# Performance work log

Hardware: AMD Instinct MI355X
Metric: run time of the kernel (lower is better)

The kernel has to match this reference:

```python
"""One hybrid decoder layer: parallel Mamba-2 SSD and stick-breaking attention branches merged by per-channel sigmoid gates (Griffin-style), followed by a causal ConvFFN.

Inputs : x (BATCH, SEQ, D_MODEL) float32 plus per-layer parameters stacked on a leading DEPTH axis.
Output : (BATCH, SEQ, D_MODEL).

Layer:
  u   = RMSNorm(x)
  P   = u @ w_in  -> [z | x_ssm, B, C | dt | q | k | v | gate logits]
  y1  = W_ssm_out( GroupRMSNorm( SSD(conv(x_ssm,B,C), dt) * silu(z) ) )
  y2  = W_att_out( StickBreaking(QKnorm(q), QKnorm(k), v) )
  x   = x + W_o( sigmoid(g1) * y1 + sigmoid(g2) * y2 )
  x   = x + W_down( silu(dwconv3(u2 W_a)) * (u2 W_b) ),  u2 = RMSNorm(x)
"""
import math
import jax, jax.numpy as jnp
from jax import lax
import numpy as np

D_MODEL = 2048
BATCH = 2
SEQ = 4096
DEPTH = 1

SSM_EXPAND = 2
D_INNER = SSM_EXPAND * D_MODEL
SSM_HEAD_DIM = 64
SSM_HEADS = D_INNER // SSM_HEAD_DIM
SSM_GROUPS = 8
SSM_HEADS_PER_GROUP = SSM_HEADS // SSM_GROUPS
SSM_STATE = 128
SSM_CONV = 4
SSM_CONV_DIM = D_INNER + 2 * SSM_GROUPS * SSM_STATE
CHUNK = 128
SB_HEADS = 16
SB_HEAD_DIM = 128
SB_WIDTH = SB_HEADS * SB_HEAD_DIM
Q_BLOCK = 128
N_BRANCHES = 2
FFN_DIM = 5632
FFN_CONV = 3
EPS = 1e-6

_SPLIT_SIZES = [D_INNER, SSM_CONV_DIM, SSM_HEADS, SB_WIDTH, SB_WIDTH, SB_WIDTH, N_BRANCHES * D_MODEL]
D_IN_PROJ = sum(_SPLIT_SIZES)
SPLIT_IDX = [int(v) for v in np.cumsum(_SPLIT_SIZES)[:-1]]


def rms_norm(x, w):
    xf = x.astype(jnp.float32)
    y = xf * lax.rsqrt(jnp.mean(xf * xf, axis=-1, keepdims=True) + EPS)
    return (y * w.astype(jnp.float32)).astype(x.dtype)


def causal_dwconv(x, w, b):
    K = w.shape[0]
    S = x.shape[1]
    xp = jnp.pad(x, ((0, 0), (K - 1, 0), (0, 0)))
    y = b
    for k in range(K):
        y = y + w[k] * xp[:, k:k + S, :]
    return y


def ssd_chunked(x, dt, a_neg, Bm, Cm):
    """Mamba-2 SSD, chunked form.
    x (b,l,h,p), dt (b,l,h), a_neg (h), Bm/Cm (b,l,g,n) -> y (b,l,h,p)."""
    b, l, h, p = x.shape
    G, E, N = SSM_GROUPS, SSM_HEADS_PER_GROUP, SSM_STATE
    nc = l // CHUNK
    dtype = x.dtype
    xc = x.reshape(b, nc, CHUNK, G, E, p)
    dtc = dt.reshape(b, nc, CHUNK, G, E)
    Bc = Bm.reshape(b, nc, CHUNK, G, N)
    Cc = Cm.reshape(b, nc, CHUNK, G, N)
    a = dtc.astype(jnp.float32) * a_neg.reshape(G, E).astype(jnp.float32)
    a = jnp.moveaxis(a, 2, -1)
    acs = jnp.cumsum(a, axis=-1)
    idx = jnp.arange(CHUNK)
    causal = idx[:, None] >= idx[None, :]
    seg = acs[..., :, None] - acs[..., None, :]
    Lmat = jnp.exp(jnp.where(causal, seg, -jnp.inf)).astype(dtype)
    xdt = xc * dtc[..., None]
    cb = jnp.einsum('bcqgn,bcsgn->bcgqs', Cc, Bc)
    y_diag = jnp.einsum('bcgqs,bcgeqs,bcsgep->bcqgep', cb, Lmat, xdt)
    decay_states = jnp.exp(acs[..., -1:] - acs).astype(dtype)
    states = jnp.einsum('bcsgn,bcges,bcsgep->bcgepn', Bc, decay_states, xdt)
    chunk_decay = jnp.exp(acs[..., -1]).astype(dtype)

    def step(hstate, inp):
        s_c, d_c = inp
        return hstate * d_c[..., None, None] + s_c, hstate

    h0 = jnp.zeros((b, G, E, p, N), dtype)
    _, prev = lax.scan(step, h0, (jnp.moveaxis(states, 1, 0), jnp.moveaxis(chunk_decay, 1, 0)))
    prev = jnp.moveaxis(prev, 0, 1)
    y_off = jnp.einsum('bcqgn,bcgepn,bcgeq->bcqgep', Cc, prev, jnp.exp(acs).astype(dtype))
    return (y_diag + y_off).reshape(b, l, h, p)


def stick_breaking_attention(q, k, v):
    """q,k,v (b,h,S,d). A[t,s] = sigmoid(z_ts) * prod_{s<j<t} (1 - sigmoid(z_tj)), s < t."""
    b, h, S, d = q.shape
    nb = S // Q_BLOCK
    scale = 1.0 / math.sqrt(d)
    key_pos = jnp.arange(S)

    def block(i):
        start = i * Q_BLOCK
        qb = lax.dynamic_slice_in_dim(q, start, Q_BLOCK, axis=2)
        z = jnp.einsum('bhqd,bhkd->bhqk', qb, k).astype(jnp.float32) * scale
        q_pos = start + jnp.arange(Q_BLOCK)
        mask = key_pos[None, :] < q_pos[:, None]
        log_beta = jax.nn.log_sigmoid(z)
        log_keep = jnp.where(mask, jax.nn.log_sigmoid(-z), 0.0)
        later = lax.cumsum(log_keep, axis=log_keep.ndim - 1, reverse=True) - log_keep
        att = jnp.where(mask, jnp.exp(log_beta + later), 0.0)
        return jnp.einsum('bhqk,bhkd->bhqd', att.astype(v.dtype), v)

    out = lax.map(block, jnp.arange(nb))
    return jnp.moveaxis(out, 0, 2).reshape(b, h, S, d)


def setup_inputs(seed: int = 0) -> dict:
    key = jax.random.key(seed)
    ks = jax.random.split(key, 24)
    f32 = jnp.float32
    L = DEPTH

    def nrm(k, shape, scale):
        return jax.random.normal(k, shape, f32) * scale

    x = jax.random.normal(ks[0], (BATCH, SEQ, D_MODEL), f32)
    norm1_w = 1.0 + nrm(ks[1], (L, D_MODEL), 0.01)
    w_in = nrm(ks[2], (L, D_MODEL, D_IN_PROJ), D_MODEL ** -0.5)
    conv_ssm_w = nrm(ks[3], (L, SSM_CONV, SSM_CONV_DIM), SSM_CONV ** -0.5)
    conv_ssm_b = nrm(ks[4], (L, SSM_CONV_DIM), 0.01)
    dt0 = jnp.exp(jax.random.uniform(ks[5], (L, SSM_HEADS), f32, math.log(1e-3), math.log(1e-1)))
    dt_bias = dt0 + jnp.log(-jnp.expm1(-dt0))
    a_log = jnp.log(jax.random.uniform(ks[6], (L, SSM_HEADS), f32, 1.0, 16.0))
    d_skip = 1.0 + nrm(ks[7], (L, SSM_HEADS), 0.01)
    ssm_norm_w = 1.0 + nrm(ks[8], (L, D_INNER), 0.01)
    q_norm_w = 1.0 + nrm(ks[9], (L, SB_HEAD_DIM), 0.01)
    k_norm_w = 1.0 + nrm(ks[10], (L, SB_HEAD_DIM), 0.01)
    gate_b = nrm(ks[11], (L, N_BRANCHES * D_MODEL), 0.01)
    w_ssm_out = nrm(ks[12], (L, D_INNER, D_MODEL), D_INNER ** -0.5)
    w_att_out = nrm(ks[13], (L, SB_WIDTH, D_MODEL), SB_WIDTH ** -0.5)
    w_o = nrm(ks[14], (L, D_MODEL, D_MODEL), D_MODEL ** -0.5)
    norm2_w = 1.0 + nrm(ks[15], (L, D_MODEL), 0.01)
    w_up = nrm(ks[16], (L, D_MODEL, 2 * FFN_DIM), D_MODEL ** -0.5)
    conv_ffn_w = nrm(ks[17], (L, FFN_CONV, FFN_DIM), FFN_CONV ** -0.5)
    conv_ffn_b = nrm(ks[18], (L, FFN_DIM), 0.01)
    w_down = nrm(ks[19], (L, FFN_DIM, D_MODEL), FFN_DIM ** -0.5)
    return {"x": x, "norm1_w": norm1_w, "w_in": w_in, "conv_ssm_w": conv_ssm_w,
            "conv_ssm_b": conv_ssm_b, "dt_bias": dt_bias, "a_log": a_log, "d_skip": d_skip,
            "ssm_norm_w": ssm_norm_w, "q_norm_w": q_norm_w, "k_norm_w": k_norm_w,
            "gate_b": gate_b, "w_ssm_out": w_ssm_out, "w_att_out": w_att_out, "w_o": w_o,
            "norm2_w": norm2_w, "w_up": w_up, "conv_ffn_w": conv_ffn_w,
            "conv_ffn_b": conv_ffn_b, "w_down": w_down}


def reference(x, norm1_w, w_in, conv_ssm_w, conv_ssm_b, dt_bias, a_log, d_skip,
              ssm_norm_w, q_norm_w, k_norm_w, gate_b, w_ssm_out, w_att_out, w_o,
              norm2_w, w_up, conv_ffn_w, conv_ffn_b, w_down):
    b, S, _ = x.shape
    for l in range(DEPTH):
        u = rms_norm(x, norm1_w[l])
        proj = u @ w_in[l]
        z, xbc, dt_raw, q, k, v, gate_logits = jnp.split(proj, SPLIT_IDX, axis=-1)

        xbc = jax.nn.silu(causal_dwconv(xbc, conv_ssm_w[l], conv_ssm_b[l]))
        xs, Bm, Cm = jnp.split(xbc, [D_INNER, D_INNER + SSM_GROUPS * SSM_STATE], axis=-1)
        dt = jax.nn.softplus(dt_raw + dt_bias[l])
        a_neg = -jnp.exp(a_log[l])
        xs_h = xs.reshape(b, S, SSM_HEADS, SSM_HEAD_DIM)
        y = ssd_chunked(xs_h, dt, a_neg,
                        Bm.reshape(b, S, SSM_GROUPS, SSM_STATE),
                        Cm.reshape(b, S, SSM_GROUPS, SSM_STATE))
        y = y + d_skip[l][:, None] * xs_h
        y = y.reshape(b, S, D_INNER) * jax.nn.silu(z)
        y = rms_norm(y.reshape(b, S, SSM_GROUPS, D_INNER // SSM_GROUPS),
                     ssm_norm_w[l].reshape(SSM_GROUPS, D_INNER // SSM_GROUPS)).reshape(b, S, D_INNER)
        y_ssm = y @ w_ssm_out[l]

        qh = rms_norm(q.reshape(b, S, SB_HEADS, SB_HEAD_DIM), q_norm_w[l]).transpose(0, 2, 1, 3)
        kh = rms_norm(k.reshape(b, S, SB_HEADS, SB_HEAD_DIM), k_norm_w[l]).transpose(0, 2, 1, 3)
        vh = v.reshape(b, S, SB_HEADS, SB_HEAD_DIM).transpose(0, 2, 1, 3)
        att = stick_breaking_attention(qh, kh, vh)
        y_att = att.transpose(0, 2, 1, 3).reshape(b, S, SB_WIDTH) @ w_att_out[l]

        gates = jax.nn.sigmoid(gate_logits + gate_b[l]).reshape(b, S, N_BRANCHES, D_MODEL)
        mixed = gates[:, :, 0, :] * y_ssm + gates[:, :, 1, :] * y_att
        x = x + mixed @ w_o[l]

        u2 = rms_norm(x, norm2_w[l])
        up = u2 @ w_up[l]
        a_in, g_in = jnp.split(up, [FFN_DIM], axis=-1)
        a_in = causal_dwconv(a_in, conv_ffn_w[l], conv_ffn_b[l])
        x = x + (jax.nn.silu(a_in) * g_in) @ w_down[l]
    return x
```

## Files before the change

### kernel.hip

```cpp
#include <hip/hip_runtime.h>
#include <hip/hip_cooperative_groups.h>
#include <cstdio>
#include <cstdint>
namespace cg = cooperative_groups;
#ifndef MK_N_LAUNCHES
#define MK_N_LAUNCHES 1
#endif
#include <hip/hip_runtime.h>
#include <cstdio>
#include <cstdint>
namespace pg8 {
#define PG8_LAS __attribute__((address_space(3)))
typedef unsigned short bf16_t;
typedef short bf16x8 __attribute__((ext_vector_type(8)));
typedef float f32x4 __attribute__((ext_vector_type(4)));
typedef unsigned u32x4 __attribute__((ext_vector_type(4)));
constexpr int BM = 256, BK = 64, HALF = 128, HTB = HALF * BK * 2  , STAGE_BYTES = 8 * HTB, NXCD = 8, WGM = 8;

__host__ __device__ __forceinline__ int lds_byte(int r, int c) { const int st = (r >> 4) * 2 + (c >> 5), rr = r & 15, cc = c & 31, ob = rr * 64 + cc * 2; return st * 1024 + (ob ^ (((ob >> 9) & 1) << 5)); }
__host__ __device__ __forceinline__ void stage_rc(int b, int& R, int& C) { const int st = b / 1024, sb = b % 1024, swz = sb ^ (((sb >> 9) & 1) << 5); R = (st >> 1) * 16 + swz / 64; C = (st & 1) * 32 + (swz % 64) / 2; }
__host__ __device__ __forceinline__ int perm32(int rho) { const int n = rho >> 4, i = rho & 15; return 8 * (i >> 2) + 4 * n + (i & 3); }

struct Unit { int pm, pn; };
struct Gemm { const bf16_t* A; const bf16_t* Bt; int M, N, K; };
// ... 203 lines not shown
            PG8_BAR; PG8_WAIT_L(0); PG8_MMA(1, 0, At, B0); PG8_BAR; PG8_SCHED;
            PG8_STAGE(PG8_SB(1, 1), b3 + hstep, voffB);
            PG8_WAIT_V(6); PG8_BAR; PG8_MMA(1, 1, At, B1); PG8_BAR;
            }
        }
        if constexpr (ALIGN_EPI) { if (wr == 0) PG8_BAR; }
        if constexpr (!Epi::AFTER_DRAIN) { E(acc, cur, wr, wc, fr, fq); S.done(cur); }
        if (!has_next) break;
#pragma unroll
        for (int a = 0; a < 2; ++a)
#pragma unroll
            for (int b = 0; b < 2; ++b)
#pragma unroll
                for (int m = 0; m < 4; ++m)
#pragma unroll
                    for (int n = 0; n < 2; ++n) acc[a][b][m][n] = (f32x4){0.f, 0.f, 0.f, 0.f};
        cur = nxt; cA = nA; cB = nB; ++ui;
        if constexpr (ALIGN_EPI) { if (wr == 1) PG8_BAR; }
    }
    PG8_WAIT_V(0);
    if constexpr (!ALIGN_EPI) { if (wr == 0) PG8_BAR; }
    PG8_BAR;
    if constexpr (Epi::AFTER_DRAIN) { E.fused(acc, cur, wr, wc, fr, fq, lds, wid, lane); S.done(cur); }
#undef PG8_SA
#undef PG8_SB
#undef PG8_STAGE
#undef PG8_LDA
#undef PG8_LDB
#undef PG8_MMA
#undef PG8_WAIT_V
#undef PG8_WAIT_L
#undef PG8_BAR
#undef PG8_SCHED
}
}

#define DI __device__ __forceinline__
#define LAS __attribute__((address_space(3)))
typedef unsigned short bf16_t;
typedef short bf16x8 __attribute__((ext_vector_type(8)));
typedef short s16x4 __attribute__((ext_vector_type(4)));
typedef float f32x4 __attribute__((ext_vector_type(4)));
typedef float f32x16 __attribute__((ext_vector_type(16)));
typedef unsigned u32x4 __attribute__((ext_vector_type(4)));
typedef LAS unsigned char* lptr;
constexpr int NTHR = 512, NWAVES = 8;
constexpr int BATCH = 2, SEQ = 4096, DM = 2048, MTOK = BATCH * SEQ;
constexpr int DIN = 4096, NPROJ = 20736;
constexpr int OFF_Z = 0, OFF_XBC = 4096, OFF_Q = 10240, OFF_K = 12288, OFF_V = 14336, OFF_G = 16384, OFF_DT = 20480;
constexpr int FFN = 5632, NUP = 2 * FFN;
constexpr float EPS = 1e-6f;
constexpr size_t MiB = 1u << 20;
constexpr size_t WS_CTL = 0, WS_WIN = 1 * MiB, WS_WSSM = 82 * MiB, WS_WATT = 98 * MiB, WS_WO = 106 * MiB, WS_WUP = 114 * MiB, WS_WDN = 158 * MiB,
                 WS_U = 180 * MiB, WS_Y = 212 * MiB, WS_PROJ = 276 * MiB, WS_SB = 600 * MiB  , WS_END = 618 * MiB;
constexpr size_t WS_ST = WS_WIN  , WS_MIX = WS_WIN  , WS_H = WS_PROJ  ;
constexpr size_t SB_STRIDE = (size_t)(MTOK / 64) * 2 * FFN * 4;
constexpr size_t CTL_ROWSS = 0, CTL_CD = 65536, CTL_BAR = 131072, CTL_BAR_BYTES = 16384;
constexpr int LDS_BYTES = 150 * 1024;

DI unsigned pk2(float lo, float hi) { return pg8::cvt_pk_bf16(lo, hi); }
DI float bflo(unsigned w) { return __uint_as_float(w << 16); }
DI float bfhi(unsigned w) { return __uint_as_float(w & 0xffff0000u); }
DI float bf1(bf16_t h) { return __uint_as_float((unsigned)h << 16); }
DI float wave_sum(float v) {
#pragma unroll
    for (int o = 1; o < 64; o <<= 1) v += __shfl_xor(v, o);
    return v;
}
DI float siluf_(float v) { return v / (1.0f + __expf(-v)); }
DI float softplusf_(float v) { return fmaxf(v, 0.f) + log1pf(__expf(-fabsf(v))); }
#define MFMA32(a, b, c) __builtin_amdgcn_mfma_f32_32x32x16_bf16((a), (b), (c), 0, 0, 0)
DI int crow(int r, int hi) { return (r & 3) + 8 * (r >> 2) + 4 * hi; }
typedef short v4i16_t __attribute__((ext_vector_type(4)));
DI s16x4 trread(lptr p) { return __builtin_bit_cast(s16x4, __builtin_amdgcn_ds_read_tr16_b64_v4i16((LAS v4i16_t*)p)); }
DI bf16x8 trfrag(lptr plo, lptr phi) { const s16x4 a = trread(plo), b = trread(phi); return __builtin_shufflevector(a, b, 0, 1, 2, 3, 4, 5, 6, 7); }
DI int tr_off(int lane, int rs) { const int i = lane & 15; return (i >> 2) * rs + (((lane >> 4) & 1) * 16 + (i & 3) * 4) * 2; }

struct Args { const float* in[20]; float* out; unsigned char* ws; int ph_lo, ph_hi; };

DI void p0_transpose_item(const float* W, int K, int N, bf16_t* WT, LAS float* scr, int item, int lane, int map) {
    const int nblk = N / 32, kb = item / nblk, nb = item % nblk, k0 = 64 * kb, n0 = 32 * nb;
    int d0 = n0;
    if (map == 1) { if (n0 >= 10304) d0 = n0 - 64; else if (n0 >= 10240) d0 = OFF_DT + (n0 - 10240); }
    if (map == 2) { const int g_ = n0 >= FFN, n1 = n0 - g_ * FFN; d0 = 256 * (n1 >> 7) + 128 * g_ + (n1 & 127); }
#pragma unroll 8
    for (int i = 0; i < 32; ++i) { const int kk = 2 * i + (lane >> 5); scr[kk * 33 + (lane & 31)] = W[(size_t)(k0 + kk) * N + n0 + (lane & 31)]; }
    asm volatile("s_waitcnt lgkmcnt(0)" ::: "memory");
    const int c = lane & 7;
#pragma unroll
    for (int j = 0; j < 4; ++j) { const int n = (lane >> 3) + 8 * j; const LAS float* s = scr + (8 * c) * 33 + n;
        u32x4 o; o.x = pk2(s[0 * 33], s[1 * 33]); o.y = pk2(s[2 * 33], s[3 * 33]); o.z = pk2(s[4 * 33], s[5 * 33]); o.w = pk2(s[6 * 33], s[7 * 33]);
        *(u32x4*)(WT + (size_t)(d0 + n) * K + k0 + 8 * c) = o; }
    asm volatile("s_waitcnt lgkmcnt(0)" ::: "memory");
}
DI void p0_prologue(const Args& a, lptr lds, int vcu, int G) {
    const int tid = threadIdx.x, lane = tid & 63, wave = tid >> 6;
    unsigned char* ws = a.ws;
    LAS float* scr = (LAS float*)(lds + wave * 16384);
    const int gw = vcu * NWAVES + wave, NGW = G * NWAVES;
    const int gt = blockIdx.x * NTHR + tid, NGT = G * NTHR;
    for (int i = gt; i < MTOK; i += NGT) ((float*)(ws + WS_CTL + CTL_ROWSS))[i] = 0.f;
    { u32x4* p = (u32x4*)((bf16_t*)(ws + WS_WIN) + (size_t)20544 * DM); const int n16 = 192 * DM * 2 / 16; for (int i = gt; i < n16; i += NGT) p[i] = (u32x4){0u, 0u, 0u, 0u}; }
    constexpr int I_IN = (DM / 64) * (20544 / 32), I_SSM = (DIN / 64) * (DM / 32), I_ATT = (DM / 64) * (DM / 32), I_O = I_ATT, I_UP = (DM / 64) * (NUP / 32), I_DN = (FFN / 64) * (DM / 32);
    constexpr int NITEMS = I_IN + I_SSM + I_ATT + I_O + I_UP + I_DN;
    for (int it = gw; it < NITEMS; it += NGW) {
        int r = it;
        if (r < I_IN)  { p0_transpose_item(a.in[2], DM, 20544, (bf16_t*)(ws + WS_WIN), scr, r, lane, 1); continue; } r -= I_IN;
        if (r < I_SSM) { p0_transpose_item(a.in[12], DIN, DM, (bf16_t*)(ws + WS_WSSM), scr, r, lane, 0); continue; } r -= I_SSM;
        if (r < I_ATT) { p0_transpose_item(a.in[13], DM, DM, (bf16_t*)(ws + WS_WATT), scr, r, lane, 0); continue; } r -= I_ATT;
        if (r < I_O)   { p0_transpose_item(a.in[14], DM, DM, (bf16_t*)(ws + WS_WO), scr, r, lane, 0); continue; } r -= I_O;
        if (r < I_UP)  { p0_transpose_item(a.in[16], DM, NUP, (bf16_t*)(ws + WS_WUP), scr, r, lane, 2); continue; } r -= I_UP;
        p0_transpose_item(a.in[19], FFN, DM, (bf16_t*)(ws + WS_WDN), scr, r, lane, 0);
    }
    const float* x = a.in[0]; const float* nw = a.in[1]; bf16_t* U = (bf16_t*)(ws + WS_U);
    for (int m = gw; m < MTOK; m += NGW) {
        const f32x4* xr = (const f32x4*)(x + (size_t)m * DM) + lane;
        f32x4 v[8]; float s = 0.f;
#pragma unroll
        for (int j = 0; j < 8; ++j) { v[j] = xr[64 * j]; s += (v[j].x * v[j].x + v[j].y * v[j].y) + (v[j].z * v[j].z + v[j].w * v[j].w); }
        const float r = 1.0f / sqrtf(wave_sum(s) * (1.0f / DM) + EPS);
        unsigned long long* o8 = (unsigned long long*)(U + (size_t)m * DM) + lane;
#pragma unroll
        for (int j = 0; j < 8; ++j) { const f32x4 w = ((const f32x4*)nw)[64 * j + lane];
            o8[64 * j] = (unsigned long long)pk2(v[j].x * r * w.x, v[j].y * r * w.y) | ((unsigned long long)pk2(v[j].z * r * w.z, v[j].w * r * w.w) << 32); }
    }
}

template <int NT> DI void conv_load(u32x4 (&raw)[NT + 3], const bf16_t* srow, int seq0, int col, int t0) {
#pragma unroll
    for (int i = 0; i < NT + 3; ++i) { const int t = t0 - 3 + i; const bool ok = (seq0 + t) >= 0; raw[i] = *(const u32x4*)(srow + (ptrdiff_t)(ok ? t : 0) * NPROJ + col); if (!ok) raw[i] = (u32x4){0u, 0u, 0u, 0u}; }
}
template <int NT> DI void conv_compute(const u32x4 (&raw)[NT + 3], int col, const float* cw, const float* cb, int t0, lptr dst, int rs, int dbyte, const LAS float* scale) {
    const int ch = col - OFF_XBC;
    float w[4][8], bs[8], h0[8], h1[8], h2[8];
#pragma unroll
    for (int k = 0; k < 4; ++k) { const f32x4 a = *(const f32x4*)(cw + (size_t)k * 6144 + ch), b = *(const f32x4*)(cw + (size_t)k * 6144 + ch + 4);
        w[k][0] = a.x; w[k][1] = a.y; w[k][2] = a.z; w[k][3] = a.w; w[k][4] = b.x; w[k][5] = b.y; w[k][6] = b.z; w[k][7] = b.w; }
    { const f32x4 a = *(const f32x4*)(cb + ch), b = *(const f32x4*)(cb + ch + 4); bs[0] = a.x; bs[1] = a.y; bs[2] = a.z; bs[3] = a.w; bs[4] = b.x; bs[5] = b.y; bs[6] = b.z; bs[7] = b.w; }
#define CV_UNPACK(dstv, r_) do { dstv[0] = bflo(r_.x); dstv[1] = bfhi(r_.x); dstv[2] = bflo(r_.y); dstv[3] = bfhi(r_.y); dstv[4] = bflo(r_.z); dstv[5] = bfhi(r_.z); dstv[6] = bflo(r_.w); dstv[7] = bfhi(r_.w); } while (0)
    CV_UNPACK(h0, raw[0]); CV_UNPACK(h1, raw[1]); CV_UNPACK(h2, raw[2]);
#pragma unroll
    for (int tt = 0; tt < NT; ++tt) {
        float cur[8], y[8]; CV_UNPACK(cur, raw[3 + tt]);
        const float sc = scale ? scale[t0 + tt] : 1.0f;
#pragma unroll
        for (int j = 0; j < 8; ++j) { const float v = bs[j] + w[0][j] * h0[j] + w[1][j] * h1[j] + w[2][j] * h2[j] + w[3][j] * cur[j]; y[j] = siluf_(v) * sc; h0[j] = h1[j]; h1[j] = h2[j]; h2[j] = cur[j]; }
        u32x4 o; o.x = pk2(y[0], y[1]); o.y = pk2(y[2], y[3]); o.z = pk2(y[4], y[5]); o.w = pk2(y[6], y[7]);
        *(LAS u32x4*)(dst + (t0 + tt) * rs + dbyte) = o;
    }
#undef CV_UNPACK
}

DI void ssd_dt(const Args& a, const bf16_t* srow, int g, LAS float* dtv, LAS float* acs, float* cd_out) {
    const int lane = threadIdx.x & 63, e = threadIdx.x >> 6, head = g * 8 + e;
    const float bias = a.in[5][head], A = -__expf(a.in[6][head]);
    const float d0 = softplusf_(bf1(srow[(size_t)(2 * lane) * NPROJ + OFF_DT + head]) + bias), d1 = softplusf_(bf1(srow[(size_t)(2 * lane + 1) * NPROJ + OFF_DT + head]) + bias);
    const float a0 = d0 * A, a1 = d1 * A; float inc = a0 + a1;
#pragma unroll
    for (int o = 1; o < 64; o <<= 1) { const float t = __shfl_up(inc, o); if (lane >= o) inc += t; }
    dtv[e * 128 + 2 * lane] = d0; dtv[e * 128 + 2 * lane + 1] = d1;
    acs[e * 128 + 2 * lane] = inc - a1; acs[e * 128 + 2 * lane + 1] = inc;
    if (cd_out && lane == 63) cd_out[head] = __expf(inc);
}

DI void ssd_states_unit(const Args& a, lptr lds, int b, int c, int g) {
    int tid_ = threadIdx.x; asm volatile("" : "+v"(tid_));
    const int tid = tid_, lane = tid & 63, wid = __builtin_amdgcn_readfirstlane(tid >> 6), r32 = lane & 31, hi = lane >> 5;
    const bf16_t* proj = (const bf16_t*)(a.ws + WS_PROJ);
    const bf16_t* srow = proj + (size_t)(b * SEQ + c * 128) * NPROJ;
    const int seq0 = c * 128;
    constexpr int RSB = 288, RSX = 544;
    lptr Bn = lds, Xn = lds + 128 * RSB; LAS float* dtv = (LAS float*)(lds + 128 * RSB + 128 * RSX); LAS float* acs = dtv + 1024; LAS float* wsc = acs + 1024;
    float* cd = (float*)(a.ws + WS_CTL + CTL_CD) + (size_t)(b * 32 + c) * 64;
    const int bcol = OFF_XBC + DIN + g * 128 + (tid & 15) * 8, xcc = tid & 31, xtg = tid >> 5;
    u32x4 rawB[11], rawX[11];
    if (tid < 256) conv_load<8>(rawB, srow, seq0, bcol, (tid >> 4) * 8);
    conv_load<8>(rawX, srow, seq0, OFF_XBC + g * 512 + xcc * 8, xtg * 8);
    ssd_dt(a, srow, g, dtv, acs, cd);
    __syncthreads();
    for (int i = tid; i < 1024; i += NTHR) { const int e = i >> 7; wsc[i] = dtv[i] * __expf(acs[e * 128 + 127] - acs[i]); }
    if (tid < 256) conv_compute<8>(rawB, bcol, a.in[3], a.in[4], (tid >> 4) * 8, Bn, RSB, (tid & 15) * 16, nullptr);
    bf16_t* ST = (bf16_t*)(a.ws + WS_ST) + (size_t)((b * 32 + c) * 64 + g * 8) * 8192;
    const int tro_b = tr_off(lane, RSB), tro_x = tr_off(lane, RSX);
    for (int r = 0; r < 2; ++r) {
        __syncthreads();
        conv_compute<8>(rawX, OFF_XBC + g * 512 + r * 256 + xcc * 8, a.in[3], a.in[4], xtg * 8, Xn, RSX, xcc * 16, wsc + (r * 4 + (xcc >> 3)) * 128);
        __syncthreads();
        if (r == 0) conv_load<8>(rawX, srow, seq0, OFF_XBC + g * 512 + 256 + xcc * 8, xtg * 8);
        const int hl = wid >> 1, nh = wid & 1;
        f32x16 acc[2][2];
#pragma unroll
        for (int i = 0; i < 2; ++i)
#pragma unroll
            for (int j = 0; j < 2; ++j)
#pragma unroll
                for (int k = 0; k < 16; ++k) acc[i][j][k] = 0.f;
#pragma unroll 2
        for (int ks = 0; ks < 8; ++ks) {
            const int krow = 16 * ks + 8 * hi;
            bf16x8 af[2], bfr[2];
#pragma unroll
            for (int pb = 0; pb < 2; ++pb) { lptr p = Xn + krow * RSX + (hl * 64 + 32 * pb) * 2 + tro_x; af[pb] = trfrag(p, p + 4 * RSX); }
#pragma unroll
            for (int nb = 0; nb < 2; ++nb) { lptr p = Bn + krow * RSB + (64 * nh + 32 * nb) * 2 + tro_b; bfr[nb] = trfrag(p, p + 4 * RSB); }
#pragma unroll
            for (int pb = 0; pb < 2; ++pb)
#pragma unroll
                for (int nb = 0; nb < 2; ++nb) acc[pb][nb] = MFMA32(af[pb], bfr[nb], acc[pb][nb]);
        }
        bf16_t* dst = ST + (size_t)(r * 4 + hl) * 8192;
#pragma unroll
        for (int pb = 0; pb < 2; ++pb)
#pragma unroll
            for (int nb = 0; nb < 2; ++nb)
#pragma unroll
                for (int i = 0; i < 16; ++i) { const unsigned w = pk2(acc[pb][nb][i], 0.f); dst[(32 * pb + crow(i, hi)) * 128 + 64 * nh + 32 * nb + r32] = (bf16_t)(w & 0xffffu); }
    }
    __syncthreads();
}

DI void attn_unit(const Args& a, lptr lds, int b, int h, int qb) {
    int tid_ = threadIdx.x; asm volatile("" : "+v"(tid_));
    const int tid = tid_, lane = tid & 63, wid = __builtin_amdgcn_readfirstlane(tid >> 6), r32 = lane & 31, hi = lane >> 5;
    const bf16_t* proj = (const bf16_t*)(a.ws + WS_PROJ);
    bf16_t* att = (bf16_t*)(a.ws + WS_U);
    const size_t rowbase = (size_t)b * SEQ; const int q0 = qb * 256;
    constexpr int RSK = 272, RSV = 288;
    lptr Qs = lds, Ks = lds, Vs = lds + 64 * RSK;
    const int dc = tid & 15, rsub = tid >> 4;
    float wn[8];
    { const f32x4 w0 = *(const f32x4*)(a.in[9] + dc * 8), w1 = *(const f32x4*)(a.in[9] + dc * 8 + 4); const float sc = 0.08838834764831845f * 1.4426950408889634f;
// ... 89 lines not shown
            }
            mydone = __all(R < -150.1f);
            if (mydone && lane == 0) flags[wid] = 1;
        }
        __syncthreads();
        { int alld = 1;
#pragma unroll
          for (int w = 0; w < 8; ++w) alld &= flags[w];
          if (alld) break; }
    }
    __syncthreads();
#undef AT_PREFETCH
    bf16_t* orow = att + (rowbase + qw0) * DM + h * 128 + r32;
#pragma unroll
    for (int d0 = 0; d0 < 4; ++d0)
#pragma unroll
        for (int i = 0; i < 16; ++i) { const unsigned w = pk2(o[d0][i], 0.f); orow[(size_t)crow(i, hi) * DM + 32 * d0] = (bf16_t)(w & 0xffffu); }
}

DI void ssd_scan(const Args& a) {
    bf16_t* ST = (bf16_t*)(a.ws + WS_ST); const float* cd = (const float*)(a.ws + WS_CTL + CTL_CD);
    const int NIT = BATCH * 64 * 8192 / 8;
    for (int it = blockIdx.x * NTHR + threadIdx.x; it < NIT; it += gridDim.x * NTHR) {
        const int b = it / (64 * 1024), rem = it % (64 * 1024), head = rem / 1024;
        float run[8];
#pragma unroll
        for (int j = 0; j < 8; ++j) run[j] = 0.f;
        u32x4* p = (u32x4*)(ST + (size_t)b * 32 * 64 * 8192 + (size_t)rem * 8);
        for (int c = 0; c < 32; ++c) {
            const u32x4 v = p[(size_t)c * (64 * 8192 / 8)]; const float d = cd[(b * 32 + c) * 64 + head];
            u32x4 o; o.x = pk2(run[0], run[1]); o.y = pk2(run[2], run[3]); o.z = pk2(run[4], run[5]); o.w = pk2(run[6], run[7]);
            p[(size_t)c * (64 * 8192 / 8)] = o;
            run[0] = run[0] * d + bflo(v.x); run[1] = run[1] * d + bfhi(v.x); run[2] = run[2] * d + bflo(v.y); run[3] = run[3] * d + bfhi(v.y);
            run[4] = run[4] * d + bflo(v.z); run[5] = run[5] * d + bfhi(v.z); run[6] = run[6] * d + bflo(v.w); run[7] = run[7] * d + bfhi(v.w);
        }
    }
}

DI void ssd_out_unit(const Args& a, lptr lds, int b, int c, int g) {
    int tid_ = threadIdx.x; asm volatile("" : "+v"(tid_));
    const int tid = tid_, lane = tid & 63, wid = __builtin_amdgcn_readfirstlane(tid >> 6), r32 = lane & 31, hi = lane >> 5;
    const bf16_t* proj = (const bf16_t*)(a.ws + WS_PROJ);
    const size_t row0 = (size_t)b * SEQ + c * 128;
    const bf16_t* srow = proj + row0 * NPROJ;
    const int seq0 = c * 128;
    constexpr int RSC = 272, RSF = 528, RSX = 288;
    lptr Cn = lds, CBf = lds + 128 * RSC, Bn = CBf + 128 * RSF, Xn = Bn; LAS float* dtv = (LAS float*)(Bn + 128 * RSX); LAS float* acs = dtv + 1024;
    bf16_t* Y = (bf16_t*)(a.ws + WS_Y);
    const int cbcol = OFF_XBC + DIN + (tid < 256 ? 1024 : 0) + g * 128 + (tid & 15) * 8, cbt0 = ((tid & 255) >> 4) * 8;
    const int xcol = OFF_XBC + g * 512 + (tid & 15) * 8, xt0 = (tid >> 4) * 4;
    u32x4 rawCB[11], rawX[7];
    conv_load<8>(rawCB, srow, seq0, cbcol, cbt0);
    conv_load<4>(rawX, srow, seq0, xcol, xt0);
    ssd_dt(a, srow, g, dtv, acs, nullptr);
    conv_compute<8>(rawCB, cbcol, a.in[3], a.in[4], cbt0, tid < 256 ? Cn : Bn, RSC, (tid & 15) * 16, nullptr);
    __syncthreads();
    { const int qbk = wid >> 1;
#pragma unroll
      for (int sbi = 0; sbi < 2; ++sbi) { const int sb = 2 * (wid & 1) + sbi;
        if (sb <= qbk) {
            f32x16 acc;
#pragma unroll
            for (int k = 0; k < 16; ++k) acc[k] = 0.f;
#pragma unroll
            for (int ks = 0; ks < 8; ++ks) { const bf16x8 af = *(const LAS bf16x8*)(Cn + (32 * qbk + r32) * RSC + (16 * ks + 8 * hi) * 2), bf_ = *(const LAS bf16x8*)(Bn + (32 * sb + r32) * RSC + (16 * ks + 8 * hi) * 2);
                acc = MFMA32(af, bf_, acc); }
#pragma unroll
            for (int i = 0; i < 16; ++i) *(LAS float*)(CBf + (32 * qbk + crow(i, hi)) * RSF + (32 * sb + r32) * 4) = acc[i];
        } } }
    const int tro_x = tr_off(lane, RSX);
    const bf16_t* PV = (const bf16_t*)(a.ws + WS_ST) + (size_t)((b * 32 + c) * 64 + g * 8) * 8192;
    for (int r = 0; r < 4; ++r) {
        const int hl = wid >> 2, e = 2 * r + hl, head = g * 8 + e, qbk = wid & 3, q = 32 * qbk + r32;
        __syncthreads();
        const bf16_t* pv = PV + (size_t)e * 8192;
        bf16x8 pvf[8][2];
#pragma unroll
        for (int ks = 0; ks < 8; ++ks)
#pragma unroll
            for (int pb = 0; pb < 2; ++pb) pvf[ks][pb] = *(const bf16x8*)(pv + (32 * pb + r32) * 128 + 16 * ks + 8 * hi);
        conv_compute<4>(rawX, xcol + r * 128, a.in[3], a.in[4], xt0, Xn, RSX, (tid & 15) * 16, nullptr);
        __syncthreads();
        if (r < 3) conv_load<4>(rawX, srow, seq0, xcol + (r + 1) * 128, xt0);
        f32x16 acc[2];
#pragma unroll
        for (int pb = 0; pb < 2; ++pb)
#pragma unroll
            for (int k = 0; k < 16; ++k) acc[pb][k] = 0.f;
#pragma unroll
        for (int ks = 0; ks < 8; ++ks) { const bf16x8 af = *(const LAS bf16x8*)(Cn + q * RSC + (16 * ks + 8 * hi) * 2);
#pragma unroll
            for (int pb = 0; pb < 2; ++pb) acc[pb] = MFMA32(af, pvf[ks][pb], acc[pb]); }
#pragma unroll
        for (int i = 0; i < 16; ++i) { const float sc = __expf(acs[e * 128 + 32 * qbk + crow(i, hi)]); acc[0][i] *= sc; acc[1][i] *= sc; }
        const float aq = acs[e * 128 + q];
        for (int ks = 0; ks <= 2 * qbk + 1; ++ks) {
            const int s0 = 16 * ks + 8 * hi;
            const f32x4 c0 = *(const LAS f32x4*)(CBf + q * RSF + s0 * 4), c1 = *(const LAS f32x4*)(CBf + q * RSF + s0 * 4 + 16);
            const f32x4 a0 = *(const LAS f32x4*)(acs + e * 128 + s0), a1 = *(const LAS f32x4*)(acs + e * 128 + s0 + 4);
            const f32x4 d0 = *(const LAS f32x4*)(dtv + e * 128 + s0), d1 = *(const LAS f32x4*)(dtv + e * 128 + s0 + 4);
            float m[8];
#pragma unroll
            for (int j = 0; j < 4; ++j) { m[j] = (s0 + j <= q) ? c0[j] * __expf(aq - a0[j]) * d0[j] : 0.f; m[4 + j] = (s0 + 4 + j <= q) ? c1[j] * __expf(aq - a1[j]) * d1[j] : 0.f; }
            u32x4 w; w.x = pk2(m[0], m[1]); w.y = pk2(m[2], m[3]); w.z = pk2(m[4], m[5]); w.w = pk2(m[6], m[7]);
            const bf16x8 af = __builtin_bit_cast(bf16x8, w);
#pragma unroll
            for (int pb = 0; pb < 2; ++pb) { lptr p = Xn + (16 * ks + 8 * hi) * RSX + (hl * 64 + 32 * pb) * 2 + tro_x; const bf16x8 xf = trfrag(p, p + 4 * RSX); acc[pb] = MFMA32(af, xf, acc[pb]); }
// ... 98 lines not shown
        __builtin_amdgcn_s_waitcnt(0);
        unsigned nloc = b.st[0], nx = b.st[1];
        if (nloc == 0u) { xcd_barrier_complete(bar, b.x, nloc, nx); b.st[0] = nloc; b.st[1] = nx; }
        const unsigned old = xb_add(&bar[XB_XSUB(b.x)], 1u);
        const unsigned gen = old / nloc;
        if (old + 1u == (gen + 1u) * nloc) {
            __builtin_amdgcn_fence(__ATOMIC_RELEASE, "agent");
            asm volatile("s_waitcnt vmcnt(0)" ::: "memory");
            const unsigned og = xb_add(&bar[XB_TOP], 1u);
            const unsigned tg = og / nx;
            if (og + 1u == (tg + 1u) * nx) xb_add(&bar[XB_TOPGEN], 1u);
            else XB_SPIN(xb_ld(&bar[XB_TOPGEN]) == tg, bar);
            __builtin_amdgcn_fence(__ATOMIC_ACQUIRE, "agent");
            xb_add(&bar[XB_XGEN(b.x)], 1u);
            asm volatile("s_waitcnt vmcnt(0)" ::: "memory");
        } else {
            XB_SPIN(xb_ld(&bar[XB_XGEN(b.x)]) == gen, bar);
            __builtin_amdgcn_fence(__ATOMIC_ACQUIRE, "agent");
            asm volatile("s_waitcnt vmcnt(0)" ::: "memory");
        }
    }
    __syncthreads();
}

#ifndef PHMASK
#define PHMASK 0x3ff
#endif
#ifndef PHREP
#define PHREP 0
#endif
__global__ void __launch_bounds__(NTHR, 2) mk_fwd(Args args) {
    extern __shared__ __attribute__((aligned(16))) unsigned char lds_raw[];
    lptr lds = (lptr)lds_raw;
    const int G = gridDim.x, bx = blockIdx.x;
    const int vcu = (G % 8 == 0) ? (bx % 8) * (G / 8) + bx / 8 : bx;
    unsigned char* ws = args.ws;
    const int lo = args.ph_lo, hi = args.ph_hi;
    volatile LAS unsigned* bst = (volatile LAS unsigned*)(lds + LDS_BYTES - 16);
    if (threadIdx.x < 4) bst[threadIdx.x] = 0u;
    __syncthreads();
    XcdBarrier bar; bar.bar = (unsigned*)(ws + WS_CTL + CTL_BAR); bar.x = 0; bar.st = bst;
    if (hi - lo > 1) bar = xcd_barrier_post((unsigned*)(ws + WS_CTL + CTL_BAR), bst);
    if (hi < 0) cg::this_grid().sync();
#define IN(k) (((PHMASK >> (k)) & 1) && lo <= (k) && (k) < hi)
#define SEAM(k) do { if (IN(k) && IN((k) + 1)) xcd_barrier(bar); } while (0)
#define REP(k) for (int rp_ = 0; rp_ < ((((PHREP) >> (k)) & 1) ? 2 : 1); ++rp_)
#define REPSYNC() do { if (rp_) xcd_barrier(bar); } while (0)
#ifdef NSYNC
    for (int i_ = 0; i_ < NSYNC; ++i_) xcd_barrier(bar);
#endif
    REP(0) { REPSYNC(); if (IN(0)) { p0_prologue(args, lds, vcu, G); __syncthreads(); } }
    SEAM(0);
#define RUN_P1() do { if (IN(1)) { \
        pg8::Gemm g{(const bf16_t*)(ws + WS_U), (const bf16_t*)(ws + WS_WIN), MTOK, NPROJ, DM}; pg8::StaticOrder S; S.init(MTOK, NPROJ, G, bx); \
        pg8::Epi<0> E{(bf16_t*)(ws + WS_PROJ), nullptr, nullptr, nullptr, nullptr, nullptr, NPROJ, 0, 0}; \
        pg8::gemm_phase<pg8::Epi<0>, pg8::StaticOrder, true, true>(lds, g, S, E); } } while (0)
    RUN_P1();
#if (PHREP >> 1) & 1
    xcd_barrier(bar); RUN_P1();
#endif
    SEAM(1);
    if (IN(2)) {
        REP(10) { REPSYNC(); for (int v = vcu; v < 256; v += G) { const int bh = v >> 3, s = v & 7;
            attn_unit(args, lds, bh >> 4, bh & 15, 15 - s); attn_unit(args, lds, bh >> 4, bh & 15, s); } }
        REP(11) { REPSYNC(); for (int u = vcu; u < 512; u += G) ssd_states_unit(args, lds, u >> 8, (u >> 3) & 31, u & 7); }
    }
    SEAM(2);
    if (IN(3)) ssd_scan(args);
    SEAM(3);
    REP(4) { REPSYNC(); if (IN(4)) { for (int u = vcu; u < 512; u += G) ssd_out_unit(args, lds, u >> 8, (u >> 3) & 31, u & 7); } }
    SEAM(4);
#define RUN_P5() do { if (IN(5)) { \
        { pg8::Gemm g{(const bf16_t*)(ws + WS_Y), (const bf16_t*)(ws + WS_WSSM), MTOK, DM, DIN}; pg8::StaticOrder S; S.init(MTOK, DM, G, bx); \
          pg8::Epi<1> E{nullptr, args.out, nullptr, (const bf16_t*)(ws + WS_PROJ), args.in[11], nullptr, DM, NPROJ, OFF_G}; \
          pg8::gemm_phase<pg8::Epi<1>, pg8::StaticOrder, true, true>(lds, g, S, E); } \
        __syncthreads(); \
        { pg8::Gemm g{(const bf16_t*)(ws + WS_U), (const bf16_t*)(ws + WS_WATT), MTOK, DM, DM}; pg8::StaticOrder S; S.init(MTOK, DM, G, bx); \
          pg8::Epi<2> E{(bf16_t*)(ws + WS_MIX), args.out, nullptr, (const bf16_t*)(ws + WS_PROJ), args.in[11] + DM, nullptr, DM, NPROJ, OFF_G + DM}; \
          pg8::gemm_phase<pg8::Epi<2>, pg8::StaticOrder, true, true>(lds, g, S, E); } } } while (0)
    RUN_P5();
#if (PHREP >> 5) & 1
    xcd_barrier(bar); RUN_P5();
#endif
    SEAM(5);
    if (IN(6)) {
        pg8::Gemm g{(const bf16_t*)(ws + WS_MIX), (const bf16_t*)(ws + WS_WO), MTOK, DM, DM}; pg8::StaticOrder S; S.init(MTOK, DM, G, bx);
        pg8::Epi<3> E{(bf16_t*)(ws + WS_U), args.out, args.in[0], nullptr, args.in[15], (float*)(ws + WS_CTL + CTL_ROWSS), DM, 0, 0};
        pg8::gemm_phase<pg8::Epi<3>, pg8::StaticOrder, true, true>(lds, g, S, E);
    }
    SEAM(6);
#define RUN_P7() do { if (IN(7)) { \
        pg8::Gemm g{(const bf16_t*)(ws + WS_U), (const bf16_t*)(ws + WS_WUP), MTOK, NUP, DM}; pg8::StaticOrder S; S.init(MTOK, NUP, G, bx); \
        pg8::EpiFfn E{(bf16_t*)(ws + WS_H), (const float*)(ws + WS_CTL + CTL_ROWSS), args.in[17], args.in[18], (float*)(ws + WS_SB), (float*)(ws + WS_SB + SB_STRIDE), (float*)(ws + WS_SB + 2 * SB_STRIDE)}; \
        pg8::gemm_phase<pg8::EpiFfn, pg8::StaticOrder, true, true>(lds, g, S, E); } } while (0)
    RUN_P7();
#if (PHREP >> 7) & 1
    xcd_barrier(bar); RUN_P7();
#endif
    SEAM(7);
    REP(8) { REPSYNC(); if (IN(8)) ffn_fixup(args); }
    SEAM(8);
    if (IN(9)) {
        pg8::Gemm g{(const bf16_t*)(ws + WS_H), (const bf16_t*)(ws + WS_WDN), MTOK, DM, FFN}; pg8::StaticOrder S; S.init(MTOK, DM, G, bx);
        pg8::Epi<5> E{nullptr, args.out, nullptr, nullptr, nullptr, nullptr, DM, 0, 0};
        pg8::gemm_phase<pg8::Epi<5>, pg8::StaticOrder, true, true>(lds, g, S, E);
    }
#undef IN
#undef SEAM
}
// ... 28 lines not shown
```

Measured before the change: 1.783 ms.

## Split dt projection columns out of main in-proj GEMM into small fp32 MFMA kernel

The main input-projection GEMM now covers only the first 20480 columns, dropping the padded dt tail tile (64 dt heads padded up to 256 columns). A dedicated small MFMA routine computes the 64 dt columns with a K-split across waves and an LDS reduction, and writes them as fp32 into a new workspace region. The SSD consumers read dt from that buffer instead of the bf16 projection, and the zeroing of the padded weight rows is removed. This saves the wasted padded GEMM tile work, at the cost of an extra serial pass over U for each 32-row block and some LDS reduction traffic.

```diff
diff --git a/kernel.hip b/kernel.hip
--- a/kernel.hip
+++ b/kernel.hip
@@ -279,7 +279,7 @@
 constexpr float EPS = 1e-6f;
 constexpr size_t MiB = 1u << 20;
 constexpr size_t WS_CTL = 0, WS_WIN = 1 * MiB, WS_WSSM = 82 * MiB, WS_WATT = 98 * MiB, WS_WO = 106 * MiB, WS_WUP = 114 * MiB, WS_WDN = 158 * MiB,
-                 WS_U = 180 * MiB, WS_Y = 212 * MiB, WS_PROJ = 276 * MiB, WS_SB = 600 * MiB  , WS_END = 618 * MiB;
+                 WS_U = 180 * MiB, WS_Y = 212 * MiB, WS_PROJ = 276 * MiB, WS_SB = 600 * MiB  , WS_DT = 618 * MiB  , WS_END = 620 * MiB;
 constexpr size_t WS_ST = WS_WIN  , WS_MIX = WS_WIN  , WS_H = WS_PROJ  ;
 constexpr size_t SB_STRIDE = (size_t)(MTOK / 64) * 2 * FFN * 4;
 constexpr size_t CTL_ROWSS = 0, CTL_CD = 65536, CTL_BAR = 131072, CTL_BAR_BYTES = 16384;
@@ -327,7 +327,6 @@
     const int gw = vcu * NWAVES + wave, NGW = G * NWAVES;
     const int gt = blockIdx.x * NTHR + tid, NGT = G * NTHR;
     for (int i = gt; i < MTOK; i += NGT) ((float*)(ws + WS_CTL + CTL_ROWSS))[i] = 0.f;
-    { u32x4* p = (u32x4*)((bf16_t*)(ws + WS_WIN) + (size_t)20544 * DM); const int n16 = 192 * DM * 2 / 16; for (int i = gt; i < n16; i += NGT) p[i] = (u32x4){0u, 0u, 0u, 0u}; }
     constexpr int I_IN = (DM / 64) * (20544 / 32), I_SSM = (DIN / 64) * (DM / 32), I_ATT = (DM / 64) * (DM / 32), I_O = I_ATT, I_UP = (DM / 64) * (NUP / 32), I_DN = (FFN / 64) * (DM / 32);
     constexpr int NITEMS = I_IN + I_SSM + I_ATT + I_O + I_UP + I_DN;
     for (int it = gw; it < NITEMS; it += NGW) {
@@ -353,6 +352,35 @@
     }
 }
 
+DI void dt_gemm(const Args& a, lptr lds, int vcu, int G) {
+    const int tid = threadIdx.x, lane = tid & 63, wid = __builtin_amdgcn_readfirstlane(tid >> 6), r32 = lane & 31, hi = lane >> 5;
+    const bf16_t* U = (const bf16_t*)(a.ws + WS_U); const bf16_t* Wd = (const bf16_t*)(a.ws + WS_WIN) + (size_t)OFF_DT * DM;
+    float* DT = (float*)(a.ws + WS_DT);
+    LAS float* red = (LAS float*)lds;
+    for (int rb = vcu; rb < MTOK / 32; rb += G) {
+        const int kbase = wid * 256 + 8 * hi;
+        f32x16 acc[2];
+#pragma unroll
+        for (int nb = 0; nb < 2; ++nb)
+#pragma unroll
+            for (int k = 0; k < 16; ++k) acc[nb][k] = 0.f;
+        const bf16_t* ap = U + (size_t)(rb * 32 + r32) * DM + kbase; const bf16_t* bp = Wd + (size_t)r32 * DM + kbase;
+#pragma unroll 4
+        for (int ks = 0; ks < 16; ++ks) { const bf16x8 af = *(const bf16x8*)(ap + 16 * ks), b0 = *(const bf16x8*)(bp + 16 * ks), b1 = *(const bf16x8*)(bp + (size_t)32 * DM + 16 * ks);
+            acc[0] = MFMA32(af, b0, acc[0]); acc[1] = MFMA32(af, b1, acc[1]); }
+#pragma unroll
+        for (int nb = 0; nb < 2; ++nb)
+#pragma unroll
+            for (int i = 0; i < 16; ++i) red[(wid * 2 + nb) * 1024 + crow(i, hi) * 32 + r32] = acc[nb][i];
+        __syncthreads();
+        for (int o = tid; o < 2048; o += NTHR) { const int nb = o >> 10, rem = o & 1023; float sacc = 0.f;
+#pragma unroll
+            for (int w = 0; w < 8; ++w) sacc += red[(w * 2 + nb) * 1024 + rem];
+            DT[(size_t)(rb * 32 + (rem >> 5)) * 64 + nb * 32 + (rem & 31)] = sacc; }
+        __syncthreads();
+    }
+}
+
 template <int NT> DI void conv_load(u32x4 (&raw)[NT + 3], const bf16_t* srow, int seq0, int col, int t0) {
 #pragma unroll
     for (int i = 0; i < NT + 3; ++i) { const int t = t0 - 3 + i; const bool ok = (seq0 + t) >= 0; raw[i] = *(const u32x4*)(srow + (ptrdiff_t)(ok ? t : 0) * NPROJ + col); if (!ok) raw[i] = (u32x4){0u, 0u, 0u, 0u}; }
@@ -378,10 +406,10 @@
 #undef CV_UNPACK
 }
 
-DI void ssd_dt(const Args& a, const bf16_t* srow, int g, LAS float* dtv, LAS float* acs, float* cd_out) {
+DI void ssd_dt(const Args& a, const float* dtrow, int g, LAS float* dtv, LAS float* acs, float* cd_out) {
     const int lane = threadIdx.x & 63, e = threadIdx.x >> 6, head = g * 8 + e;
     const float bias = a.in[5][head], A = -__expf(a.in[6][head]);
-    const float d0 = softplusf_(bf1(srow[(size_t)(2 * lane) * NPROJ + OFF_DT + head]) + bias), d1 = softplusf_(bf1(srow[(size_t)(2 * lane + 1) * NPROJ + OFF_DT + head]) + bias);
+    const float d0 = softplusf_(dtrow[(2 * lane) * 64 + head] + bias), d1 = softplusf_(dtrow[(2 * lane + 1) * 64 + head] + bias);
     const float a0 = d0 * A, a1 = d1 * A; float inc = a0 + a1;
 #pragma unroll
     for (int o = 1; o < 64; o <<= 1) { const float t = __shfl_up(inc, o); if (lane >= o) inc += t; }
@@ -403,7 +431,7 @@
     u32x4 rawB[11], rawX[11];
     if (tid < 256) conv_load<8>(rawB, srow, seq0, bcol, (tid >> 4) * 8);
     conv_load<8>(rawX, srow, seq0, OFF_XBC + g * 512 + xcc * 8, xtg * 8);
-    ssd_dt(a, srow, g, dtv, acs, cd);
+    ssd_dt(a, (const float*)(a.ws + WS_DT) + (size_t)(b * SEQ + c * 128) * 64, g, dtv, acs, cd);
     __syncthreads();
     for (int i = tid; i < 1024; i += NTHR) { const int e = i >> 7; wsc[i] = dtv[i] * __expf(acs[e * 128 + 127] - acs[i]); }
     if (tid < 256) conv_compute<8>(rawB, bcol, a.in[3], a.in[4], (tid >> 4) * 8, Bn, RSB, (tid & 15) * 16, nullptr);
@@ -599,7 +627,7 @@
     u32x4 rawCB[11], rawX[7];
     conv_load<8>(rawCB, srow, seq0, cbcol, cbt0);
     conv_load<4>(rawX, srow, seq0, xcol, xt0);
-    ssd_dt(a, srow, g, dtv, acs, nullptr);
+    ssd_dt(a, (const float*)(a.ws + WS_DT) + row0 * 64, g, dtv, acs, nullptr);
     conv_compute<8>(rawCB, cbcol, a.in[3], a.in[4], cbt0, tid < 256 ? Cn : Bn, RSC, (tid & 15) * 16, nullptr);
     __syncthreads();
     { const int qbk = wid >> 1;
@@ -804,9 +832,10 @@
     REP(0) { REPSYNC(); if (IN(0)) { p0_prologue(args, lds, vcu, G); __syncthreads(); } }
     SEAM(0);
 #define RUN_P1() do { if (IN(1)) { \
-        pg8::Gemm g{(const bf16_t*)(ws + WS_U), (const bf16_t*)(ws + WS_WIN), MTOK, NPROJ, DM}; pg8::StaticOrder S; S.init(MTOK, NPROJ, G, bx); \
+        pg8::Gemm g{(const bf16_t*)(ws + WS_U), (const bf16_t*)(ws + WS_WIN), MTOK, OFF_DT, DM}; pg8::StaticOrder S; S.init(MTOK, OFF_DT, G, bx); \
         pg8::Epi<0> E{(bf16_t*)(ws + WS_PROJ), nullptr, nullptr, nullptr, nullptr, nullptr, NPROJ, 0, 0}; \
-        pg8::gemm_phase<pg8::Epi<0>, pg8::StaticOrder, true, true>(lds, g, S, E); } } while (0)
+        pg8::gemm_phase<pg8::Epi<0>, pg8::StaticOrder, true, true>(lds, g, S, E); \
+        dt_gemm(args, lds, vcu, G); } } while (0)
     RUN_P1();
 #if (PHREP >> 1) & 1
     xcd_barrier(bar); RUN_P1();
```

Result: no change. 1.762 ms (-1.2%).
